# Kernel optimization log

Hardware: AMD Instinct MI355X
Metric: run time of the kernel (lower is better)

## Reference

```python
import math
import jax, jax.numpy as jnp
from jax import lax

D_MODEL = 1024
BATCH = 32
SEQ = 2048
DEPTH = 2

GRID_W = 64
CTX_LEN = 256
MIX_W = D_MODEL
D_FF = 4 * D_MODEL
N_EVEN = (DEPTH + 1) // 2
N_ODD = DEPTH // 2
DEEPNORM_ALPHA = (2.0 * DEPTH) ** 0.25
DEEPNORM_BETA = (8.0 * DEPTH) ** -0.25
LN_EPS = 1e-5
N_MOD = 6

HY_W = MIX_W // 2
HY_SHORT = 3
HY_BANDS = 16
HY_PE_DIM = 2 * HY_BANDS + 1
HY_FFN = 64
HY_DECAY_MIN = -math.log(1e-2) / 1.5
HY_DECAY_MAX = -math.log(1e-2) / 0.3

HEAD_DIM = 64
SWA_HEADS = (MIX_W - HY_W) // HEAD_DIM
SWA_KV_HEADS = 2
SWA_GROUP = SWA_HEADS // SWA_KV_HEADS
WINDOW = 128
SWA_BLOCK = 128
ROPE_BASE = 10000.0

E_HY_COLS = 3 * HY_W
E_Q_COLS = SWA_HEADS * HEAD_DIM
E_KV_COLS = SWA_KV_HEADS * HEAD_DIM
E_IN_COLS = E_HY_COLS + E_Q_COLS + 2 * E_KV_COLS

RW_HEAD = 64
RW_W = MIX_W // 2
RW_HEADS = RW_W // RW_HEAD
RW_DECAY_LORA = 64
RW_AAA_LORA = 64
RW_GATE_LORA = 128
RW_GN_EPS = 64e-5
RW_COLS = 3 * RW_W + 2 * RW_DECAY_LORA + 2 * RW_AAA_LORA + RW_GATE_LORA

DN_HEAD = 128
DN_W = MIX_W - RW_W
DN_HEADS = DN_W // DN_HEAD
DN_SHORT = 3
DN_CHUNK = 64
DN_COLS = 4 * DN_W + 4 * DN_HEADS
O_IN_COLS = RW_COLS + DN_COLS


F32 = jnp.float32


def layer_norm(x, g, b):
    xf = x.astype(F32)
    mu = jnp.mean(xf, -1, keepdims=True)
    var = jnp.mean(jnp.square(xf - mu), -1, keepdims=True)
    return ((xf - mu) * lax.rsqrt(var + LN_EPS) * g + b).astype(x.dtype)


def l2_normalize(t, eps=1e-6):
    tf = t.astype(F32)
    return tf * lax.rsqrt(jnp.sum(tf * tf, -1, keepdims=True) + eps)


def centred_conv(u, w):
    width = w.shape[0]
    pad = width // 2
    L = u.shape[1]
    up = jnp.pad(u, ((0, 0), (pad, pad), (0, 0)))
    out = up[:, 0:L] * w[0]
    for j in range(1, width):
        out = out + up[:, j:j + L] * w[j]
    return out


def sq_relu_mlp(h, w1, w2):
    return jnp.square(jax.nn.relu(h @ w1)) @ w2


def hyena_filters(L, w1, b1, w2, b2, freq, w3, decay):
    t = jnp.arange(L, dtype=F32)
    t_norm = t / max(L - 1, 1)
    bands = jnp.linspace(1e-4, HY_BANDS - 1, HY_BANDS, dtype=F32)
    ang = 2.0 * math.pi * t[:, None] * bands[None, :] / L
    pe = jnp.concatenate([t_norm[:, None], jnp.cos(ang), -jnp.sin(ang)], axis=-1)
    h = jnp.sin(freq * (pe @ w1 + b1))
    h = jnp.sin(freq * (h @ w2 + b2))
    h = (h @ w3) * jnp.exp(-t_norm[:, None] * jnp.abs(decay))
    return h[:, :HY_W], h[:, HY_W:]


def bidir_long_conv(u, h_fwd, h_bwd, bias):
    L = u.shape[1]
    k = jnp.concatenate([h_fwd, jnp.zeros_like(h_fwd[:1]), h_bwd[:0:-1]], axis=0)
    uf = jnp.fft.rfft(u.astype(F32), n=2 * L, axis=1)
    kf = jnp.fft.rfft(k.astype(F32), n=2 * L, axis=0)
    y = jnp.fft.irfft(uf * kf[None], n=2 * L, axis=1)[:, :L]
    return (y + u.astype(F32) * bias).astype(u.dtype)


def hyena_mixer(p, conv_w, w1, b1, w2, b2, freq, w3, decay, bias):
    z = centred_conv(p, conv_w)
    x0, x1, v = jnp.split(z, 3, axis=-1)
    h_f, h_b = hyena_filters(p.shape[1], w1, b1, w2, b2, freq, w3, decay)
    return x0 * bidir_long_conv(x1 * v, h_f, h_b, bias)


def axial_rope(t):
    L = t.shape[1]
    pos = jnp.arange(L, dtype=jnp.int32)
    half = HEAD_DIM // 2
    quarter = half // 2
    inv_freq = ROPE_BASE ** (-jnp.arange(quarter, dtype=F32) / quarter)
    tf = t.astype(F32)

    def rot(u, p):
        ang = p.astype(F32)[:, None] * inv_freq[None, :]
        cos = jnp.cos(ang)[None, :, None, :]
        sin = jnp.sin(ang)[None, :, None, :]
        u1, u2 = u[..., :quarter], u[..., quarter:]
        return jnp.concatenate([u1 * cos - u2 * sin, u1 * sin + u2 * cos], axis=-1)

    out = jnp.concatenate([rot(tf[..., :half], pos // GRID_W), rot(tf[..., half:], pos % GRID_W)], axis=-1)
    return out.astype(t.dtype)


def sink_softmax(s, sink):
    sk = sink.astype(F32)[None, :, :, None, None]
    m = jnp.maximum(jnp.max(s, -1, keepdims=True), sk)
    p = jnp.exp(s - m)
    return p / (jnp.sum(p, -1, keepdims=True) + jnp.exp(sk - m))


def windowed_attention_latent(q, k, v, kc, vc, sink):
    bsz, L = q.shape[0], q.shape[1]
    n_blk = L // SWA_BLOCK
    span = SWA_BLOCK + 2 * WINDOW
    scale = HEAD_DIM ** -0.5
    kp = jnp.pad(k, ((0, 0), (WINDOW, WINDOW), (0, 0), (0, 0)))
    vp = jnp.pad(v, ((0, 0), (WINDOW, WINDOW), (0, 0), (0, 0)))

    def one_block(b):
        start = b * SWA_BLOCK
        qb = lax.dynamic_slice_in_dim(q, start, SWA_BLOCK, axis=1)
        kb = lax.dynamic_slice_in_dim(kp, start, span, axis=1)
        vb = lax.dynamic_slice_in_dim(vp, start, span, axis=1)
        qpos = start + jnp.arange(SWA_BLOCK)
        kpos = start - WINDOW + jnp.arange(span)
        ok = (jnp.abs(qpos[:, None] - kpos[None, :]) <= WINDOW) & (kpos[None, :] >= 0) & (kpos[None, :] < L)
        s_loc = jnp.einsum('bqhgd,bkhd->bhgqk', qb, kb).astype(F32) * scale
        s_loc = jnp.where(ok, s_loc, -jnp.inf)
        s_ctx = jnp.einsum('bqhgd,bchd->bhgqc', qb, kc).astype(F32) * scale
        p = sink_softmax(jnp.concatenate([s_loc, s_ctx], axis=-1), sink).astype(v.dtype)
        return (jnp.einsum('bhgqk,bkhd->bqhgd', p[..., :span], vb)
                + jnp.einsum('bhgqc,bchd->bqhgd', p[..., span:], vc))

    o = lax.map(one_block, jnp.arange(n_blk))
    return jnp.moveaxis(o, 0, 1).reshape(bsz, L, SWA_HEADS * HEAD_DIM)


def context_attention(qc, kc, vc, sink):
    bsz, Lc = qc.shape[0], qc.shape[1]
    s = jnp.einsum('bqhgd,bchd->bhgqc', qc, kc).astype(F32) * (HEAD_DIM ** -0.5)
    p = sink_softmax(s, sink).astype(vc.dtype)
    return jnp.einsum('bhgqc,bchd->bqhgd', p, vc).reshape(bsz, Lc, SWA_HEADS * HEAD_DIM)


def split_swa(p):
    bsz, L = p.shape[0], p.shape[1]
    o1 = E_HY_COLS
    o2 = o1 + E_Q_COLS
    o3 = o2 + E_KV_COLS
    q = p[..., o1:o2].reshape(bsz, L, SWA_HEADS, HEAD_DIM)
    k = p[..., o2:o3].reshape(bsz, L, SWA_KV_HEADS, HEAD_DIM)
    v = p[..., o3:].reshape(bsz, L, SWA_KV_HEADS, HEAD_DIM)
    return q, k, v


def even_mixer(h_lat, h_ctx, w_in, w_out, hy_conv, hy_w1, hy_b1, hy_w2, hy_b2, hy_freq, hy_w3,
               hy_decay, hy_bias, sink, ctx_out):
    bsz, L = h_lat.shape[0], h_lat.shape[1]
    Lc = h_ctx.shape[1]
    p_lat = h_lat @ w_in
    p_ctx = h_ctx @ w_in
    sink_g = sink.reshape(SWA_KV_HEADS, SWA_GROUP)
    q, k, v = split_swa(p_lat)
    qc, kc, vc = split_swa(p_ctx)
    q = axial_rope(q).reshape(bsz, L, SWA_KV_HEADS, SWA_GROUP, HEAD_DIM)
    k = axial_rope(k)
    y_a = hyena_mixer(p_lat[..., :E_HY_COLS], hy_conv, hy_w1, hy_b1, hy_w2, hy_b2, hy_freq, hy_w3,
                      hy_decay, hy_bias)
    y_b = windowed_attention_latent(q, k, v, kc, vc, sink_g)
    y_lat = jnp.concatenate([y_a, y_b], axis=-1) @ w_out
    if not ctx_out:
        return y_lat, None
    yc_a = hyena_mixer(p_ctx[..., :E_HY_COLS], hy_conv, hy_w1, hy_b1, hy_w2, hy_b2, hy_freq, hy_w3,
                       hy_decay, hy_bias)
    yc_b = context_attention(qc.reshape(bsz, Lc, SWA_KV_HEADS, SWA_GROUP, HEAD_DIM), kc, vc, sink_g)
    y_ctx = jnp.concatenate([yc_a, yc_b], axis=-1) @ w_out
    return y_lat, y_ctx


def _heads(t):
    return t.astype(F32).reshape(t.shape[0], t.shape[1], RW_HEADS, RW_HEAD)


def rwkv7_features(p, mu, w0, w2, a0, a2, g2, k_k, k_a):
    bsz, L = p.shape[0], p.shape[1]
    pp = jnp.pad(p, ((0, 0), (1, 1), (0, 0)))
    p = p + mu * (0.5 * (pp[:, :-2] + pp[:, 2:]) - p)
    o1, o2, o3 = RW_W, 2 * RW_W, 3 * RW_W
    o4 = o3 + 2 * RW_DECAY_LORA
    o5 = o4 + 2 * RW_AAA_LORA
    r, k, v = p[..., :o1], p[..., o1:o2], p[..., o2:o3]
    wd = p[..., o3:o4].reshape(bsz, L, 2, RW_DECAY_LORA)
    ad = p[..., o4:o5].reshape(bsz, L, 2, RW_AAA_LORA)
    gd = p[..., o5:]
    w_log = -jax.nn.softplus(-(w0 + jnp.einsum('bldr,drc->bldc', jnp.tanh(wd), w2))) - 0.5
    decay = jnp.exp(-jnp.exp(w_log.astype(F32)))
    a = jax.nn.sigmoid(a0 + jnp.einsum('bldr,drc->bldc', ad, a2))
    g = jax.nn.sigmoid(gd) @ g2
    kk = l2_normalize((k * k_k).reshape(bsz, L, RW_HEADS, RW_HEAD)).reshape(bsz, L, RW_W)
    k_dir = k[:, :, None] * (1.0 + (a - 1.0) * k_a)
    b_dir = kk[:, :, None] * a
    return r, v, g, kk, decay, k_dir, b_dir


def rwkv7_scan(r, decay, k, v, kk, b, s0, reverse):
    def step(S, inp):
        r_t, w_t, k_t, v_t, kk_t, b_t = inp
        sa = jnp.einsum('bhvk,bhk->bhv', S, kk_t)
        S = S * w_t[:, :, None, :] - sa[..., None] * b_t[:, :, None, :] + v_t[..., None] * k_t[:, :, None, :]
        return S, jnp.einsum('bhvk,bhk->bhv', S, r_t)

    xs = tuple(jnp.moveaxis(t, 1, 0) for t in (r, decay, k, v, kk, b))
    S, ys = lax.scan(step, s0, xs, reverse=reverse)
    return jnp.moveaxis(ys, 0, 1), S
# ... rest of the reference not shown
```

## Files before the change

kernel.hip:

```cpp
#include <hip/hip_runtime.h>
#include <hip/hip_cooperative_groups.h>
#include <cstdio>
#include <cstdint>
namespace cg = cooperative_groups;

typedef unsigned short u16;
typedef __attribute__((ext_vector_type(8))) short bf16x8;
typedef __attribute__((ext_vector_type(4))) float f32x4;
typedef __attribute__((ext_vector_type(16))) float f32x16;

#define DEV __device__ __forceinline__

constexpr int NLAT = 65536, NCTX = 8192, NTOK = 73728;
constexpr int PS0 = 2304;
constexpr int PS1 = 4096;
constexpr int DNO = 1920;
constexpr float ALPHA = 1.4142135623730951f;

constexpr size_t OFF_WIN0 = 0;
constexpr size_t OFF_WOUT0 = OFF_WIN0 + (size_t)2304 * 1024 * 2;
constexpr size_t OFF_W1_0 = OFF_WOUT0 + (size_t)1024 * 1024 * 2;
constexpr size_t OFF_W1_1 = OFF_W1_0 + (size_t)4096 * 1024 * 2;
constexpr size_t OFF_W2_0 = OFF_W1_1 + (size_t)4096 * 1024 * 2;
constexpr size_t OFF_W2_1 = OFF_W2_0 + (size_t)4096 * 1024 * 2;
constexpr size_t OFF_WIN1 = OFF_W2_1 + (size_t)4096 * 1024 * 2;
constexpr size_t OFF_WOUT1 = OFF_WIN1 + (size_t)4096 * 1024 * 2;
constexpr size_t OFF_MODV = OFF_WOUT1 + (size_t)1024 * 1024 * 2;
constexpr size_t OFF_KR2048 = OFF_MODV + (size_t)2 * 33 * 6144 * 4;
constexpr size_t OFF_KR256 = OFF_KR2048 + (size_t)512 * 4096 * 2;
constexpr size_t OFF_ROPE = OFF_KR256 + (size_t)512 * 512 * 2;
constexpr size_t OFF_BSUM = OFF_ROPE + 8192;
constexpr size_t OFF_G2T = OFF_BSUM + (size_t)65536 * 16 * 4;
constexpr size_t OFF_BAR = OFF_G2T + (size_t)512 * 128 * 2;
constexpr size_t OFF_X = (size_t)64 << 20;
constexpr size_t OFF_HY = OFF_X + (size_t)NTOK * 1024 * 2;
constexpr size_t OFF_BIG = OFF_HY + (size_t)NTOK * 1024 * 2;
constexpr size_t WS_NEED = OFF_BIG + (size_t)NTOK * 4096 * 2;
static_assert(OFF_BAR + 16384 <= OFF_X, "ws map");
constexpr size_t SO_U = 0;
constexpr size_t SO_X0 = SO_U + (size_t)512 * 32 * 2048 * 2;
constexpr size_t SO_UC = SO_X0 + (size_t)512 * 32 * 2048 * 2;
constexpr size_t SO_X0C = SO_UC + (size_t)512 * 32 * 256 * 2;

struct Params {
  const float *x, *c, *ctx, *c_ctx, *mod_w, *mod_b, *ln_g, *ln_b, *mlp_w1, *mlp_w2, *e_w_in, *e_w_out, *hy_conv,
      *hy_w1, *hy_b1, *hy_w2, *hy_b2, *hy_freq, *hy_w3, *hy_decay, *hy_bias, *attn_sink, *o_w_in, *o_w_out,
      *rw_mu, *rw_w0, *rw_w2, *rw_a0, *rw_a2, *rw_g2, *rw_kk, *rw_ka, *rw_rk, *rw_lnx_g, *rw_lnx_b,
      *dn_conv, *dn_A_log, *dn_dt_bias, *dn_norm_g;
  float* out;
  char* ws;
};

typedef float f32x2_t __attribute__((ext_vector_type(2)));
typedef __bf16 bf16x2_t __attribute__((ext_vector_type(2)));
DEV u16 f2bf(float f) { return __builtin_bit_cast(u16, (__bf16)f); }
DEV float bf2f(u16 h) { return __uint_as_float(((unsigned)h) << 16); }
DEV float bflo(unsigned u) { return __uint_as_float(u << 16); }
DEV float bfhi(unsigned u) { return __uint_as_float(u & 0xffff0000u); }
DEV unsigned pack2(float a, float b) { f32x2_t v = {a, b}; return __builtin_bit_cast(unsigned, __builtin_convertvector(v, bf16x2_t)); }
DEV void unpack8(const uint4& v, float* f) {
  f[0] = bflo(v.x); f[1] = bfhi(v.x); f[2] = bflo(v.y); f[3] = bfhi(v.y);
  f[4] = bflo(v.z); f[5] = bfhi(v.z); f[6] = bflo(v.w); f[7] = bfhi(v.w);
}
DEV uint4 pack8(const float* f) {
  uint4 v; v.x = pack2(f[0], f[1]); v.y = pack2(f[2], f[3]); v.z = pack2(f[4], f[5]); v.w = pack2(f[6], f[7]); return v;
}
DEV int modrow(int r) { return r < NLAT ? (r >> 11) : 32; }
DEV float sigm(float x) { return 1.f / (1.f + __expf(-x)); }
DEV float silu(float x) { return x / (1.f + __expf(-x)); }
DEV float softplus(float x) { return fmaxf(x, 0.f) + __logf(1.f + __expf(-fabsf(x))); }
DEV float fast_tanh(float x) { return 1.f - 2.f / (1.f + __expf(2.f * x)); }
DEV float wave_sum(float v) {
#pragma unroll
  for (int o = 32; o > 0; o >>= 1) v += __shfl_xor(v, o, 64);
  return v;
}

extern __shared__ __attribute__((aligned(16))) char dyn_smem[];
#define LAS __attribute__((address_space(3)))
constexpr int HALF_LDS = 65536;
constexpr int HS_OFF = 2 * HALF_LDS + 2048;
constexpr int LDS_BYTES = HS_OFF + 256;
#define VTID ((int)(threadIdx.x & 255))
#define VHALF ((int)__builtin_amdgcn_readfirstlane((int)(threadIdx.x >> 8)))
#define VBID ((int)(blockIdx.x * 2 + VHALF))
#define VNB ((int)(gridDim.x * 2))
DEV void hsync() {
  LAS unsigned* cnt = (LAS unsigned*)(dyn_smem + HS_OFF) + VHALF * 16;
  asm volatile("s_waitcnt vmcnt(0) lgkmcnt(0)" ::: "memory");
  unsigned tgt = 0u;
  if ((threadIdx.x & 63) == 0) {
    const unsigned old = __hip_atomic_fetch_add(cnt, 1u, __ATOMIC_RELAXED, __HIP_MEMORY_SCOPE_WORKGROUP);
    tgt = (old & ~3u) + 4u;
  }
  tgt = __builtin_amdgcn_readfirstlane(tgt);
  while (__hip_atomic_load(cnt, __ATOMIC_RELAXED, __HIP_MEMORY_SCOPE_WORKGROUP) < tgt) __builtin_amdgcn_s_sleep(0);
  asm volatile("s_waitcnt lgkmcnt(0)" ::: "memory");
}
#define HSYNC() hsync()

DEV void transpose_tile(const float* __restrict__ src, int K, int N, int Npad, u16* __restrict__ dst, int tile,
                               u16* sm) {
  const int tid = VTID;
  const int ntn = Npad >> 6;
  const int tk = tile / ntn, tn = tile - tk * ntn;
  const int n = tid & 63, kq = tid >> 6;
  const int gn = tn * 64 + n;
#pragma unroll 4
  for (int i = 0; i < 16; ++i) {
    int k = kq + 4 * i;
    float v = (gn < N) ? src[(size_t)(tk * 64 + k) * N + gn] : 0.f;
    sm[n * 66 + k] = f2bf(v);
  }
  HSYNC();
  const int n2 = tid >> 2, q = tid & 3;
  const unsigned* s32 = (const unsigned*)sm + (n2 * 66 + q * 16) / 2;
  uint4 a, b;
  a.x = s32[0]; a.y = s32[1]; a.z = s32[2]; a.w = s32[3];
  b.x = s32[4]; b.y = s32[5]; b.z = s32[6]; b.w = s32[7];
  u16* d = dst + (size_t)(tn * 64 + n2) * K + tk * 64 + q * 16;
  *(uint4*)d = a;
  *(uint4*)(d + 8) = b;
  HSYNC();
}

DEV void modv_item(const Params& p, int it, float* sl) {
  const int tid = VTID;
  const int l = it / 288, rem = it % 288, cc = rem / 3, rg = rem % 3;
  for (int idx = tid; idx < 11 * 1024; idx += 256) {
    int r = rg * 11 + (idx >> 10), k = idx & 1023;
    float cv = (r < 32) ? p.c[r * 1024 + k] : p.c_ctx[k];
    sl[idx] = cv / (1.f + expf(-cv));
  }
  HSYNC();
  const int cl = tid & 63, kg = tid >> 6;
  const int col = cc * 64 + cl;
  float acc[11];
#pragma unroll
  for (int r = 0; r < 11; ++r) acc[r] = 0.f;
  const float* w = p.mod_w + (size_t)l * 1024 * 6144 + (size_t)(kg * 256) * 6144 + col;
#pragma unroll 8
  for (int k = 0; k < 256; ++k) {
    float wv = w[(size_t)k * 6144];
#pragma unroll
    for (int r = 0; r < 11; ++r) acc[r] += sl[r * 1024 + kg * 256 + k] * wv;
  }
  HSYNC();
  float* red = sl;
#pragma unroll
  for (int r = 0; r < 11; ++r) red[(kg * 11 + r) * 64 + cl] = acc[r];
  HSYNC();
  for (int idx = tid; idx < 11 * 64; idx += 256) {
    int r = idx >> 6, c2 = idx & 63;
    float v = red[(0 * 11 + r) * 64 + c2] + red[(1 * 11 + r) * 64 + c2] + red[(2 * 11 + r) * 64 + c2] + red[(3 * 11 + r) * 64 + c2];
    int gcol = cc * 64 + c2;
    ((float*)(p.ws + OFF_MODV))[(size_t)(l * 33 + rg * 11 + r) * 6144 + gcol] = v + p.mod_b[l * 6144 + gcol];
  }
  HSYNC();
}

DEV void filter_item(const Params& p, int it, float* sm) {
  const int L = it < 2048 ? 2048 : 256;
  const int t = it < 2048 ? it : it - 2048;
  u16* R = (u16*)(p.ws + (L == 2048 ? OFF_KR2048 : OFF_KR256));
  float* pe = sm; float* h1 = sm + 64; float* h2 = sm + 128;
  const int tid = VTID;
  const float tn = (float)t / (float)(L - 1);
  if (tid < 33) {
    float v;
    if (tid == 0) v = tn;
    else {
      int i = (tid - 1) & 15;
      double band = 1e-4 + (double)i * ((15.0 - 1e-4) / 15.0);
      double ang = 2.0 * 3.14159265358979323846 * (double)t * band / (double)L;
      v = (tid <= 16) ? (float)cos(ang) : (float)(-sin(ang));
    }
    pe[tid] = v;
  }
  HSYNC();
  if (tid < 64) {
    float acc = p.hy_b1[tid];
#pragma unroll 11
    for (int i = 0; i < 33; ++i) acc += pe[i] * p.hy_w1[i * 64 + tid];
    h1[tid] = sinf(p.hy_freq[tid] * acc);
  }
  HSYNC();
  if (tid < 64) {
    float acc = p.hy_b2[tid];
#pragma unroll 16
    for (int i = 0; i < 64; ++i) acc += h1[i] * p.hy_w2[i * 64 + tid];
    h2[tid] = sinf(p.hy_freq[tid] * acc);
  }
  HSYNC();
#pragma unroll 1
  for (int q = 0; q < 4; ++q) {
    int o = tid + 256 * q;
    float acc = 0.f;
#pragma unroll 16
    for (int i = 0; i < 64; ++i) acc += h2[i] * p.hy_w3[i * 1024 + o];
    float val = acc * expf(-tn * fabsf(p.hy_decay[o]));
    if (o < 512) {
      if (t == 0) val += p.hy_bias[o];
      R[(size_t)o * 2 * L + L - t] = f2bf(val);
    } else {
      int c = o - 512;
      if (t >= 1) R[(size_t)c * 2 * L + L + t] = f2bf(val);
      else R[(size_t)c * 2 * L] = 0;
    }
  }
  HSYNC();
}

DEV void phase_prep(const Params& p, char* smem) {
  constexpr int T_IN0 = 16 * 36, T_OUT = 16 * 16, T_W = 16 * 64;
  constexpr int E0 = T_IN0, E1 = E0 + T_OUT, E2 = E1 + T_W, E3 = E2 + T_W, E4 = E3 + T_W, E5 = E4 + T_W,
                E6 = E5 + T_W, E7 = E6 + T_OUT, E8 = E7 + 576, E9 = E8 + 2304, E10 = E9 + 1, E11 = E10 + 16;
  for (int it = VBID; it < E11; it += VNB) {
    if (it >= E10) transpose_tile(p.rw_g2, 128, 512, 512, (u16*)(p.ws + OFF_G2T), it - E10, (u16*)smem);
    else if (it < E0) transpose_tile(p.e_w_in, 1024, 2304, 2304, (u16*)(p.ws + OFF_WIN0), it, (u16*)smem);
    else if (it < E1) transpose_tile(p.e_w_out, 1024, 1024, 1024, (u16*)(p.ws + OFF_WOUT0), it - E0, (u16*)smem);
    else if (it < E2) transpose_tile(p.mlp_w1, 1024, 4096, 4096, (u16*)(p.ws + OFF_W1_0), it - E1, (u16*)smem);
    else if (it < E3) transpose_tile(p.mlp_w1 + (size_t)1024 * 4096, 1024, 4096, 4096, (u16*)(p.ws + OFF_W1_1), it - E2, (u16*)smem);
    else if (it < E4) transpose_tile(p.mlp_w2, 4096, 1024, 1024, (u16*)(p.ws + OFF_W2_0), it - E3, (u16*)smem);
    else if (it < E5) transpose_tile(p.mlp_w2 + (size_t)1024 * 4096, 4096, 1024, 1024, (u16*)(p.ws + OFF_W2_1), it - E4, (u16*)smem);
    else if (it < E6) transpose_tile(p.o_w_in, 1024, 3984, 4096, (u16*)(p.ws + OFF_WIN1), it - E5, (u16*)smem);
    else if (it < E7) transpose_tile(p.o_w_out, 1024, 1024, 1024, (u16*)(p.ws + OFF_WOUT1), it - E6, (u16*)smem);
    else if (it < E8) modv_item(p, it - E7, (float*)smem);
    else if (it < E9) filter_item(p, it - E8, (float*)smem);
    else {
      float2* tab = (float2*)(p.ws + OFF_ROPE);
      for (int q = 0; q < 4; ++q) {
        int e = VTID * 4 + q;
        int pos = e >> 4, i = e & 15;
        float inv = powf(10000.f, -(float)i / 16.f);
        float ang = (float)pos * inv;
        tab[e] = make_float2(cosf(ang), sinf(ang));
      }
    }
  }
}

DEV void phase_init(const Params& p) {
  const float* mv = (const float*)(p.ws + OFF_MODV);
  u16* X = (u16*)(p.ws + OFF_X);
  u16* HM = (u16*)(p.ws + OFF_HY);
  const size_t total = (size_t)NTOK * 128;
  for (size_t i = (size_t)VBID * 256 + VTID; i < total; i += (size_t)VNB * 256) {
    int r = (int)(i >> 7), c8 = (int)(i & 127) * 8;
    const float* src = r < NLAT ? p.x + (size_t)r * 1024 + c8 : p.ctx + (size_t)(r - NLAT) * 1024 + c8;
    float4 v0 = *(const float4*)src, v1 = *(const float4*)(src + 4);
    const float* m = mv + (size_t)modrow(r) * 6144 + c8;
    float4 h0 = *(const float4*)m, h1 = *(const float4*)(m + 4);
    float4 s0 = *(const float4*)(m + 1024), s1 = *(const float4*)(m + 1028);
    float f[8] = {v0.x, v0.y, v0.z, v0.w, v1.x, v1.y, v1.z, v1.w};
    float sh[8] = {h0.x, h0.y, h0.z, h0.w, h1.x, h1.y, h1.z, h1.w};
    float sc[8] = {s0.x, s0.y, s0.z, s0.w, s1.x, s1.y, s1.z, s1.w};
    float g[8];
#pragma unroll
    for (int j = 0; j < 8; ++j) g[j] = f[j] * (1.f + sc[j]) + sh[j];
    *(uint4*)(X + (size_t)r * 1024 + c8) = pack8(f);
    *(uint4*)(HM + (size_t)r * 1024 + c8) = pack8(g);
  }
}

template <int EPI>
DEV void gemm_phase(const u16* __restrict__ A, int lda, const u16* __restrict__ Bt, int K, int M, int N,
                    u16* __restrict__ C, int ldc, const float* __restrict__ gate, char* smem) {
  const int tid = threadIdx.x, lane = tid & 63, wave = tid >> 6;
  const int wm = wave >> 2, wn = wave & 3;
  const int fr = lane & 15, fq = lane >> 4;
  const int tn = N >> 8, tm = M >> 8, tiles = tm * tn;
  const int nk = K >> 6;
  const int drow = wave * 8 + (lane >> 3);
  const int dchunk = (lane & 7) ^ ((drow >> 1) & 7);
  const size_t lda64 = (size_t)lda * 64, ldb64 = (size_t)K * 64;
  const int sw = fr >> 1;
  const bool xcd_order = (gridDim.x & 7) == 0 && (tm & 31) == 0;
  const int mx = tm >> 3;
#define G_COORDS(IT, M0, N0)                                                   \
  {                                                                            \
    int tm_i, tn_i;                                                            \
    if (xcd_order) {                                                           \
      const int x = (IT) & 7, local = (IT) >> 3;                               \
      const int mg = local / (4 * tn), r = local - mg * 4 * tn;                \
      tn_i = r >> 2;                                                           \
      tm_i = x * mx + mg * 4 + (r & 3);                                        \
    } else { tm_i = (IT) / tn; tn_i = (IT) - tm_i * tn; }                      \
    M0 = tm_i << 8; N0 = tn_i << 8;                                            \
  }
  int m0 = 0, n0 = 0;
  const u16* ag = A;
  const u16* bg = Bt;
  bool primed = false;
  for (int it = blockIdx.x; it < tiles; it += gridDim.x) {
    if (!primed) {
      G_COORDS(it, m0, n0)
      ag = A + (size_t)(m0 + drow) * lda + dchunk * 8;
      bg = Bt + (size_t)(n0 + drow) * K + dchunk * 8;
    }
    f32x4 acc[8][4];
#pragma unroll
    for (int i = 0; i < 8; ++i)
#pragma unroll
      for (int j = 0; j < 4; ++j) acc[i][j] = (f32x4){0.f, 0.f, 0.f, 0.f};
#define G_ISSUE(KT, ST)                                                                                  \
  {                                                                                                      \
    const u16* a2 = ag + (KT)*64;                                                                        \
    const u16* b2 = bg + (KT)*64;                                                                        \
    char* la = smem + (ST)*65536 + wave * 1024;                                                          \
    _Pragma("unroll") for (int j = 0; j < 4; ++j) {                                                      \
      __builtin_amdgcn_global_load_lds((const unsigned*)(a2 + j * lda64), (unsigned*)(la + j * 8192), 16, 0, 0);          \
      __builtin_amdgcn_global_load_lds((const unsigned*)(b2 + j * ldb64), (unsigned*)(la + 32768 + j * 8192), 16, 0, 0);  \
    }                                                                                                    \
  }
    if (!primed) G_ISSUE(0, 0)
    for (int kt = 0; kt < nk; ++kt) {
      asm volatile("s_waitcnt vmcnt(0)" ::: "memory");
      __syncthreads();
      if (kt + 1 < nk) G_ISSUE(kt + 1, (kt + 1) & 1)
      const u16* As = (const u16*)(smem + (kt & 1) * 65536);
      const u16* Bs = As + 16384;
#define LDA(i, ks) (*(const bf16x8*)(As + (wm * 128 + (i) * 16 + fr) * 64 + ((((ks) * 4 + fq) ^ sw) * 8)))
#define LDB(j, ks) (*(const bf16x8*)(Bs + (wn * 64 + (j) * 16 + fr) * 64 + ((((ks) * 4 + fq) ^ sw) * 8)))
#define SB __builtin_amdgcn_sched_barrier(0)
#define MFMA_H(R, X0, Y0) acc[R][0] = __builtin_amdgcn_mfma_f32_16x16x32_bf16(X0, Y0, acc[R][0], 0, 0, 0);
#define MFMA_T(R, X0, X1, Y0, Y1, Y2, Y3)                                                  \
  acc[R][1] = __builtin_amdgcn_mfma_f32_16x16x32_bf16(X0, Y1, acc[R][1], 0, 0, 0);         \
  acc[R][2] = __builtin_amdgcn_mfma_f32_16x16x32_bf16(X0, Y2, acc[R][2], 0, 0, 0);         \
  acc[R][3] = __builtin_amdgcn_mfma_f32_16x16x32_bf16(X0, Y3, acc[R][3], 0, 0, 0);         \
  acc[R + 1][0] = __builtin_amdgcn_mfma_f32_16x16x32_bf16(X1, Y0, acc[R + 1][0], 0, 0, 0); \
  acc[R + 1][1] = __builtin_amdgcn_mfma_f32_16x16x32_bf16(X1, Y1, acc[R + 1][1], 0, 0, 0); \
  acc[R + 1][2] = __builtin_amdgcn_mfma_f32_16x16x32_bf16(X1, Y2, acc[R + 1][2], 0, 0, 0); \
  acc[R + 1][3] = __builtin_amdgcn_mfma_f32_16x16x32_bf16(X1, Y3, acc[R + 1][3], 0, 0, 0);
      {
        bf16x8 b0 = LDB(0, 0), b1 = LDB(1, 0), b2 = LDB(2, 0), b3 = LDB(3, 0);
        bf16x8 a0 = LDA(0, 0), a1 = LDA(1, 0);
        bf16x8 n0, n1, c0, c1, c2, c3;
        SB; MFMA_H(0, a0, b0) SB; n0 = LDA(2, 0); n1 = LDA(3, 0); SB; MFMA_T(0, a0, a1, b0, b1, b2, b3) SB;
        MFMA_H(2, n0, b0) SB; a0 = LDA(4, 0); a1 = LDA(5, 0); SB; MFMA_T(2, n0, n1, b0, b1, b2, b3) SB;
        MFMA_H(4, a0, b0) SB; n0 = LDA(6, 0); n1 = LDA(7, 0); SB; MFMA_T(4, a0, a1, b0, b1, b2, b3) SB;
        MFMA_H(6, n0, b0) SB;
        c0 = LDB(0, 1); c1 = LDB(1, 1); c2 = LDB(2, 1); c3 = LDB(3, 1); a0 = LDA(0, 1); a1 = LDA(1, 1);
        SB; MFMA_T(6, n0, n1, b0, b1, b2, b3) SB;
        MFMA_H(0, a0, c0) SB; n0 = LDA(2, 1); n1 = LDA(3, 1); SB; MFMA_T(0, a0, a1, c0, c1, c2, c3) SB;
        MFMA_H(2, n0, c0) SB; a0 = LDA(4, 1); a1 = LDA(5, 1); SB; MFMA_T(2, n0, n1, c0, c1, c2, c3) SB;
        MFMA_H(4, a0, c0) SB; n0 = LDA(6, 1); n1 = LDA(7, 1); SB; MFMA_T(4, a0, a1, c0, c1, c2, c3) SB;
        MFMA_H(6, n0, c0) MFMA_T(6, n0, n1, c0, c1, c2, c3) SB;
      }
#undef LDA
#undef LDB
#undef SB
#undef MFMA_H
#undef MFMA_T
    }
    const int cm0 = m0, cn0 = n0;
    primed = false;
    if (it + (int)gridDim.x < tiles) {
      G_COORDS(it + (int)gridDim.x, m0, n0)
      ag = A + (size_t)(m0 + drow) * lda + dchunk * 8;
      bg = Bt + (size_t)(n0 + drow) * K + dchunk * 8;
      G_ISSUE(0, 0)
      primed = true;
    }
    u16* Cs = (u16*)(smem + 65536);
#pragma unroll 1
    for (int hp = 0; hp < 2; ++hp) {
      asm volatile("s_waitcnt lgkmcnt(0)" ::: "memory");
      __builtin_amdgcn_s_barrier();
      asm volatile("" ::: "memory");
      if (wm == hp) {
#pragma unroll
        for (int i = 0; i < 8; ++i)
#pragma unroll
          for (int j = 0; j < 4; ++j)
#pragma unroll
            for (int e = 0; e < 4; ++e) {
              float v = acc[i][j][e];
              if (EPI == 1) { v = fmaxf(v, 0.f); v = v * v; }
              Cs[(i * 16 + fq * 4 + e) * 264 + wn * 64 + j * 16 + fr] = f2bf(v);
            }
      }
      asm volatile("s_waitcnt lgkmcnt(0)" ::: "memory");
      __builtin_amdgcn_s_barrier();
      asm volatile("" ::: "memory");
#pragma unroll 2
      for (int q = 0; q < 8; ++q) {
        const int chunk = tid + q * 512;
        const int row = chunk >> 5, cc = chunk & 31;
        uint4 cv = *(const uint4*)(Cs + row * 264 + cc * 8);
        const int grow = cm0 + hp * 128 + row;
        u16* dst = C + (size_t)grow * ldc + cn0 + cc * 8;
        if (EPI == 2) {
          float a[8], xo[8], y[8];
          unpack8(cv, a);
          unpack8(*(const uint4*)dst, xo);
          const float* gr = gate + (size_t)modrow(grow) * 6144 + cn0 + cc * 8;
          float4 g0 = *(const float4*)gr, g1 = *(const float4*)(gr + 4);
          float gg[8] = {g0.x, g0.y, g0.z, g0.w, g1.x, g1.y, g1.z, g1.w};
#pragma unroll
          for (int j = 0; j < 8; ++j) y[j] = ALPHA * xo[j] + gg[j] * a[j];
          cv = pack8(y);
        }
        *(uint4*)dst = cv;
      }
    }
    asm volatile("s_waitcnt lgkmcnt(0)" ::: "memory");
    __builtin_amdgcn_s_barrier();
    asm volatile("" ::: "memory");
  }
#undef G_ISSUE
#undef G_COORDS
}

template <bool FINAL>
DEV void ln_phase(const Params& p, int M, const float* __restrict__ g, const float* __restrict__ b,
                         const float* __restrict__ modl  , int shi, int sci) {
  u16* X = (u16*)(p.ws + OFF_X);
  u16* HM = (u16*)(p.ws + OFF_HY);
  const int lane = VTID & 63;
  const int gw = VBID * 4 + (VTID >> 6), nw = VNB * 4;
  uint4 nx0 = make_uint4(0u, 0u, 0u, 0u), nx1 = nx0;
  if (gw < M) {
    nx0 = *(const uint4*)(X + (size_t)gw * 1024 + lane * 8);
    nx1 = *(const uint4*)(X + (size_t)gw * 1024 + 512 + lane * 8);
  }
  for (int row = gw; row < M; row += nw) {
    u16* xr = X + (size_t)row * 1024;
    float f[16];
    unpack8(nx0, f);
    unpack8(nx1, f + 8);
    if (row + nw < M) {
      nx0 = *(const uint4*)(xr + (size_t)nw * 1024 + lane * 8);
      nx1 = *(const uint4*)(xr + (size_t)nw * 1024 + 512 + lane * 8);
    }
    float s = 0.f, q = 0.f;
#pragma unroll
    for (int j = 0; j < 16; ++j) { s += f[j]; q += f[j] * f[j]; }
#pragma unroll
    for (int o = 32; o > 0; o >>= 1) { s += __shfl_xor(s, o, 64); q += __shfl_xor(q, o, 64); }
    const float mu = s * (1.f / 1024.f);
    const float rs = rsqrtf(fmaxf(q * (1.f / 1024.f) - mu * mu, 0.f) + 1e-5f);
#pragma unroll
    for (int j = 0; j < 16; ++j) f[j] -= mu;
#pragma unroll
    for (int hh = 0; hh < 2; ++hh) {
      const int c0 = hh * 512 + lane * 8;
      float y[8];
#pragma unroll
      for (int j = 0; j < 8; ++j) y[j] = f[hh * 8 + j] * rs * g[c0 + j] + b[c0 + j];
      if (FINAL) {
        float* o = p.out + (size_t)row * 1024 + c0;
        *(float4*)o = make_float4(y[0], y[1], y[2], y[3]);
        *(float4*)(o + 4) = make_float4(y[4], y[5], y[6], y[7]);
      } else {
        *(uint4*)(xr + c0) = pack8(y);
        const float* m = modl + (size_t)modrow(row) * 6144;
        float h[8];
#pragma unroll
        for (int j = 0; j < 8; ++j) h[j] = y[j] * (1.f + m[sci * 1024 + c0 + j]) + m[shi * 1024 + c0 + j];
        *(uint4*)(HM + (size_t)row * 1024 + c0) = pack8(h);
      }
    }
  }
}

DEV void hyprep_item(const Params& p, int it, char* smem) {
  u16* su = (u16*)smem;
  u16* sx = su + 64 * 66;
  const u16* P = (const u16*)(p.ws + OFF_BIG);
  const int tid = VTID;
  const int ct = it & 7, st = it >> 3;
  int b, t0, L, rowbase;
  u16 *U, *X0;
  if (st < 1024) { b = st >> 5; t0 = (st & 31) * 64; L = 2048; rowbase = b * 2048;
    U = (u16*)((char*)p.out + SO_U); X0 = (u16*)((char*)p.out + SO_X0); }
  else { int s2 = st - 1024; b = s2 >> 2; t0 = (s2 & 3) * 64; L = 256; rowbase = NLAT + b * 256;
    U = (u16*)((char*)p.out + SO_UC); X0 = (u16*)((char*)p.out + SO_X0C); }
  const int c0 = ct * 64;
  {
    const int t = tid >> 2, cq = tid & 3;
    float z[3][16];
#pragma unroll
    for (int g = 0; g < 3; ++g)
#pragma unroll
      for (int j = 0; j < 16; ++j) z[g][j] = 0.f;
#pragma unroll
    for (int tap = 0; tap < 3; ++tap) {
      const int tt = t0 + t + tap - 1;
      if (tt >= 0 && tt < L) {
#pragma unroll
        for (int g = 0; g < 3; ++g) {
          const int col = g * 512 + c0 + cq * 16;
          const u16* src = P + (size_t)(rowbase + tt) * PS0 + col;
          float f[16];
          unpack8(*(const uint4*)src, f);
          unpack8(*(const uint4*)(src + 8), f + 8);
          const float* w = p.hy_conv + tap * 1536 + col;
#pragma unroll
          for (int j = 0; j < 16; ++j) z[g][j] += f[j] * w[j];
        }
      }
    }
#pragma unroll
    for (int j = 0; j < 16; ++j) {
      su[t * 66 + cq * 16 + j] = f2bf(z[1][j] * z[2][j]);
      sx[t * 66 + cq * 16 + j] = f2bf(z[0][j]);
    }
  }
  HSYNC();
  {
    const int c = tid >> 2, tq = tid & 3;
    unsigned wu[8], wx[8];
#pragma unroll
    for (int j = 0; j < 8; ++j) {
      wu[j] = (unsigned)su[(tq * 16 + 2 * j) * 66 + c] | ((unsigned)su[(tq * 16 + 2 * j + 1) * 66 + c] << 16);
      wx[j] = (unsigned)sx[(tq * 16 + 2 * j) * 66 + c] | ((unsigned)sx[(tq * 16 + 2 * j + 1) * 66 + c] << 16);
    }
    const size_t o = ((size_t)(c0 + c) * 32 + b) * L + t0 + tq * 16;
    *(uint4*)(U + o) = make_uint4(wu[0], wu[1], wu[2], wu[3]);
    *(uint4*)(U + o + 8) = make_uint4(wu[4], wu[5], wu[6], wu[7]);
    *(uint4*)(X0 + o) = make_uint4(wx[0], wx[1], wx[2], wx[3]);
    *(uint4*)(X0 + o + 8) = make_uint4(wx[4], wx[5], wx[6], wx[7]);
  }
  HSYNC();
}

DEV void rope_item(const Params& p, int it) {
  u16* P = (u16*)(p.ws + OFF_BIG);
  const float2* tab = (const float2*)(p.ws + OFF_ROPE);
  const int task = it * 256 + VTID;
  const int row = task / 40, rem = task - row * 40;
  const int head = rem >> 2, pr = rem & 3;
  const int d0 = (pr >> 1) * 32 + (pr & 1) * 8;
  const int t = row & 2047;
  const int posc = (pr >> 1) ? (t & 63) : (t >> 6);
  const int fi0 = (pr & 1) * 8;
  u16* ptr = P + (size_t)row * PS0 + 1536 + head * 64 + d0;
  float u1[8], u2[8], o1[8], o2[8];
  unpack8(*(const uint4*)ptr, u1);
  unpack8(*(const uint4*)(ptr + 16), u2);
#pragma unroll
  for (int j = 0; j < 8; ++j) {
    float2 cs = tab[posc * 16 + fi0 + j];
    o1[j] = u1[j] * cs.x - u2[j] * cs.y;
    o2[j] = u1[j] * cs.y + u2[j] * cs.x;
  }
  *(uint4*)ptr = pack8(o1);
  *(uint4*)(ptr + 16) = pack8(o2);
}

DEV void phase_hyprep_rope(const Params& p, char* smem) {
  constexpr int NH = 9216, NR = 10240;
  for (int it = VBID; it < NH + NR; it += VNB) {
    if (it < NH) hyprep_item(p, it, smem);
    else rope_item(p, it - NH);
  }
}

template <int L, int NT>
DEV void conv_item(const Params& p, int c, int th, char* smem) {
  const u16* R = (const u16*)(p.ws + (L == 2048 ? OFF_KR2048 : OFF_KR256)) + (size_t)c * 2 * L;
  const u16* U = (const u16*)((const char*)p.out + (L == 2048 ? SO_U : SO_UC));
  const u16* X0 = (const u16*)((const char*)p.out + (L == 2048 ? SO_X0 : SO_X0C));
  u16* Y = (u16*)(p.ws + OFF_HY);
  u16* Rs0 = (u16*)smem;
  u16* Rs1 = Rs0 + 2 * L + 8;
  const int tid = VTID, lane = tid & 63, wave = tid >> 6;
  for (int i = tid; i < 2 * L; i += 256) {
    Rs0[i] = R[i];
    Rs1[i] = (i + 1 < 2 * L) ? R[i + 1] : (u16)0;
  }
  HSYNC();
  const int r = lane & 31, h = lane >> 5;
  const char* lanebase = (r & 1) ? (const char*)Rs1 + 2 * (8 * h - r + L - 1) : (const char*)Rs0 + 2 * (8 * h - r + L);
  const u16* Ub = U + ((size_t)c * 32 + r) * L + 8 * h;
  const int tw0 = th * 1024 + wave * NT * 32;
  f32x16 acc[NT];
#pragma unroll
  for (int i = 0; i < NT; ++i)
#pragma unroll
    for (int e = 0; e < 16; ++e) acc[i][e] = 0.f;
  uint4 nb = *(const uint4*)Ub;
  for (int st = 0; st < L / 16; ++st) {
    uint4 cur = nb;
    if (st + 1 < L / 16) nb = *(const uint4*)(Ub + (st + 1) * 16);
    bf16x8 bfrag = *(bf16x8*)&cur;
#pragma unroll
    for (int i = 0; i < NT; ++i) {
      const unsigned* ap = (const unsigned*)(lanebase + 2 * (st * 16 - (tw0 + i * 32)));
      uint4 av = make_uint4(ap[0], ap[1], ap[2], ap[3]);
      acc[i] = __builtin_amdgcn_mfma_f32_32x32x16_bf16(*(bf16x8*)&av, bfrag, acc[i], 0, 0, 0);
    }
  }
  const int rowbase = (L == 2048) ? r * 2048 : NLAT + r * 256;
#pragma unroll
  for (int i = 0; i < NT; ++i) {
#pragma unroll
    for (int g4 = 0; g4 < 4; ++g4) {
      const int tt = tw0 + i * 32 + 8 * g4 + 4 * h;
      uint2 xv = *(const uint2*)(X0 + ((size_t)c * 32 + r) * L + tt);
      float x0[4] = {bflo(xv.x), bfhi(xv.x), bflo(xv.y), bfhi(xv.y)};
#pragma unroll
      for (int e = 0; e < 4; ++e) Y[(size_t)(rowbase + tt + e) * 1024 + c] = f2bf(acc[i][g4 * 4 + e] * x0[e]);
    }
  }
  HSYNC();
}

DEV void attn_item(const Params& p, int b, int hq, int qb, bool isctx, char* smem) {
  const u16* P = (const u16*)(p.ws + OFF_BIG);
  u16* Y = (u16*)(p.ws + OFF_HY);
  u16* Ks = (u16*)smem;
  u16* Vt = Ks + 64 * 72;
  const int tid = VTID, lane = tid & 63, wave = tid >> 6;
  const int nq = lane & 15, quad = lane >> 4;
  const int qrow = (isctx ? NLAT + b * 256 : b * 2048) + qb * 64 + wave * 16 + nq;
  const int qpos = qb * 64 + wave * 16 + nq;
  const int hkv = hq >> 2;
  const int kcol = 2048 + hkv * 64, vcol = 2176 + hkv * 64;
  bf16x8 qf[2];
#pragma unroll
  for (int ks = 0; ks < 2; ++ks)
    qf[ks] = *(const bf16x8*)(P + (size_t)qrow * PS0 + 1536 + hq * 64 + ks * 32 + quad * 8);
  float m = p.attn_sink[hq];
  float lsum = (quad == 0) ? 1.f : 0.f;
  f32x4 oacc[4];
#pragma unroll
  for (int n = 0; n < 4; ++n) oacc[n] = (f32x4){0.f, 0.f, 0.f, 0.f};
  const int nloc = isctx ? 0 : 5;
  for (int ti = 0; ti < nloc + 4; ++ti) {
    int krow0, k0 = 0;
    bool masked;
    if (ti < nloc) {
      k0 = qb * 64 - 128 + ti * 64;
      if (k0 < 0 || k0 >= 2048) continue;
      krow0 = b * 2048 + k0; masked = true;
    } else { krow0 = NLAT + b * 256 + (ti - nloc) * 64; masked = false; }
    HSYNC();
    {
      const int key = tid >> 2, part = tid & 3;
      const u16* kp = P + (size_t)(krow0 + key) * PS0 + kcol + part * 16;
      const u16* vp = P + (size_t)(krow0 + key) * PS0 + vcol + part * 16;
      uint4 k0v = *(const uint4*)kp, k1v = *(const uint4*)(kp + 8);
      uint4 v0v = *(const uint4*)vp, v1v = *(const uint4*)(vp + 8);
      *(uint4*)(Ks + key * 72 + part * 16) = k0v;
      *(uint4*)(Ks + key * 72 + part * 16 + 8) = k1v;
      unsigned vw[8] = {v0v.x, v0v.y, v0v.z, v0v.w, v1v.x, v1v.y, v1v.z, v1v.w};
#pragma unroll
      for (int j = 0; j < 8; ++j) {
        Vt[(part * 16 + 2 * j) * 72 + key] = (u16)(vw[j] & 0xffffu);
        Vt[(part * 16 + 2 * j + 1) * 72 + key] = (u16)(vw[j] >> 16);
      }
    }
    HSYNC();
    f32x4 s[4];
#pragma unroll
    for (int n = 0; n < 4; ++n) {
      s[n] = (f32x4){0.f, 0.f, 0.f, 0.f};
#pragma unroll
      for (int ks = 0; ks < 2; ++ks) {
        bf16x8 kf = *(const bf16x8*)(Ks + (n * 16 + nq) * 72 + ks * 32 + quad * 8);
        s[n] = __builtin_amdgcn_mfma_f32_16x16x32_bf16(kf, qf[ks], s[n], 0, 0, 0);
      }
    }
    float mx = -1e30f;
#pragma unroll
    for (int n = 0; n < 4; ++n)
#pragma unroll
      for (int e = 0; e < 4; ++e) {
        float v = s[n][e] * 0.125f;
        if (masked) {
          int kpos = k0 + n * 16 + quad * 4 + e;
          int d = qpos - kpos;
          if (d > 128 || d < -128) v = -1e30f;
        }
        s[n][e] = v;
        mx = fmaxf(mx, v);
      }
    mx = fmaxf(mx, __shfl_xor(mx, 16, 64));
    mx = fmaxf(mx, __shfl_xor(mx, 32, 64));
    const float mn = fmaxf(m, mx);
    const float al = __expf(m - mn);
    m = mn;
    float ps = 0.f;
#pragma unroll
    for (int n = 0; n < 4; ++n)
#pragma unroll
      for (int e = 0; e < 4; ++e) { float pv = __expf(s[n][e] - mn); s[n][e] = pv; ps += pv; }
    lsum = lsum * al + ps;
#pragma unroll
    for (int n = 0; n < 4; ++n)
#pragma unroll
      for (int e = 0; e < 4; ++e) oacc[n][e] *= al;
#pragma unroll
    for (int hh = 0; hh < 2; ++hh) {
      uint4 pw;
      pw.x = pack2(s[2 * hh][0], s[2 * hh][1]); pw.y = pack2(s[2 * hh][2], s[2 * hh][3]);
      pw.z = pack2(s[2 * hh + 1][0], s[2 * hh + 1][1]); pw.w = pack2(s[2 * hh + 1][2], s[2 * hh + 1][3]);
      bf16x8 pb = *(bf16x8*)&pw;
#pragma unroll
      for (int n = 0; n < 4; ++n) {
        const u16* vr = Vt + (n * 16 + nq) * 72 + quad * 4;
        uint2 va = *(const uint2*)(vr + (2 * hh) * 16);
        uint2 vb = *(const uint2*)(vr + (2 * hh + 1) * 16);
        uint4 vv = make_uint4(va.x, va.y, vb.x, vb.y);
        oacc[n] = __builtin_amdgcn_mfma_f32_16x16x32_bf16(*(bf16x8*)&vv, pb, oacc[n], 0, 0, 0);
      }
    }
  }
  lsum += __shfl_xor(lsum, 16, 64);
  lsum += __shfl_xor(lsum, 32, 64);
  const float inv = 1.f / lsum;
  u16* yo = Y + (size_t)qrow * 1024 + 512 + hq * 64 + quad * 4;
#pragma unroll
  for (int n = 0; n < 4; ++n) {
    uint2 w;
    w.x = pack2(oacc[n][0] * inv, oacc[n][1] * inv);
    w.y = pack2(oacc[n][2] * inv, oacc[n][3] * inv);
    *(uint2*)(yo + n * 16) = w;
  }
  HSYNC();
}

DEV void phase_conv_attn(const Params& p, char* smem) {
  constexpr int N0 = 1024, N1 = N0 + 512, N2 = N1 + 8192, N3 = N2 + 1024;
#pragma unroll 1
  for (int it = VBID; it < N0; it += VNB) conv_item<2048, 8>(p, it >> 1, it & 1, smem);
  __builtin_amdgcn_sched_barrier(0);
#pragma unroll 1
  for (int it = VBID; it < N3; it += VNB) {
    if (it < N0) continue;
    if (it < N1) conv_item<256, 2>(p, it - N0, 0, smem);
  }
  __builtin_amdgcn_sched_barrier(0);
#pragma unroll 1
  for (int it = VBID; it < N3; it += VNB) {
    if (it < N1) continue;
    if (it < N2) { int a = it - N1; attn_item(p, a >> 8, (a >> 5) & 7, a & 31, false, smem); }
    else { int a = it - N2; attn_item(p, a >> 5, (a >> 2) & 7, a & 3, true, smem); }
  }
}

DEV void lds_wave_sync() {
  asm volatile("s_waitcnt lgkmcnt(0)" ::: "memory");
  __builtin_amdgcn_wave_barrier();
}

DEV void rwkv_item(const Params& p, int ri, char* smem) {
  const u16* P = (const u16*)(p.ws + OFF_BIG);
  u16* O4 = (u16*)p.out;
  float* BS = (float*)(p.ws + OFF_BSUM);
  const int tid0 = VTID;
  const int wp0 = tid0 >> 7;
  const int cid = ri * 2 + wp0;
  const int b = cid >> 4, d = (cid >> 3) & 1, h = cid & 7;
  f32x4 S[4][2];
#pragma unroll
  for (int i = 0; i < 4; ++i)
#pragma unroll
    for (int j = 0; j < 2; ++j) S[i][j] = (f32x4){0.f, 0.f, 0.f, 0.f};
  uint4 bw[2][4];
  float l0[4];
  {
    const int lane = tid0 & 63, wi = (tid0 >> 6) & 1, fr = lane & 15, fq = lane >> 4;
    const float* wsrc = (wi == 0 ? p.rw_w2 : p.rw_a2) + (size_t)d * 64 * 512 + h * 64;
    const float* bsrc = (wi == 0 ? p.rw_w0 : p.rw_a0) + d * 512 + h * 64;
#pragma unroll
    for (int nt = 0; nt < 4; ++nt) {
      l0[nt] = bsrc[nt * 16 + fr];
#pragma unroll
      for (int ks = 0; ks < 2; ++ks) {
        __builtin_amdgcn_sched_barrier(0);
        float f[8];
        const float* wp_ = wsrc + (size_t)(ks * 32 + fq * 8) * 512 + nt * 16 + fr;
#pragma unroll
        for (int j = 0; j < 8; ++j) f[j] = wp_[j * 512];
        bw[ks][nt] = pack8(f);
      }
    }
  }
  uint4 pre[5][3];
#define RW_LOAD(CI)                                                                                 \
  {                                                                                                 \
    const int seg_ = (CI) < 16 ? 0 : 1;                                                             \
    const int ch_ = seg_ ? (CI)-16 : (CI);                                                          \
    const int Ls_ = seg_ ? 2048 : 256;                                                              \
    const int rb_ = seg_ ? b * 2048 : NLAT + b * 256;                                               \
    const int sidx_ = ch_ * 16 + stt;                                                               \
    const int t_ = d == 0 ? sidx_ : Ls_ - 1 - sidx_;                                                \
    const u16* prow_ = P + (size_t)(rb_ + t_) * PS1 + spart * 8;                                    \
    _Pragma("unroll") for (int g = 0; g < 5; ++g) {                                                 \
      const int col_ = g < 3 ? g * 512 + h * 64 : (g == 3 ? 1536 + d * 64 : 1664 + d * 64);         \
      _Pragma("unroll") for (int tap = 0; tap < 3; ++tap) {                                         \
        const int tt_ = t_ + tap - 1;                                                               \
        if (tt_ >= 0 && tt_ < Ls_) pre[g][tap] = *(const uint4*)(prow_ + (ptrdiff_t)(tap - 1) * PS1 + col_); \
        else pre[g][tap] = make_uint4(0u, 0u, 0u, 0u);                                              \
      }                                                                                             \
    }                                                                                               \
  }
  {
    const int pt = tid0 & 127, stt = pt >> 3, spart = pt & 7;
    RW_LOAD(0)
  }
  for (int cidx = 0; cidx < 144; ++cidx) {
    asm volatile("" ::: "memory");
    int tid = tid0;
    asm volatile("" : "+v"(tid));
    const int lane = tid & 63, wave = tid >> 6, wp = wave >> 1, wi = wave & 1, pt = tid & 127;
    const int fr = lane & 15, fq = lane >> 4, stt = pt >> 3, spart = pt & 7;
    const int seg = cidx < 16 ? 0 : 1;
    const int ch = seg ? cidx - 16 : cidx;
    const int Ls = seg ? 2048 : 256;
    char* base = smem + wp * 32768;
    u16* RK = (u16*)base;
    u16* KD = RK + 1152;
    u16* KK = KD + 1152;
    u16* AB = KK + 1152;
    u16* VT = AB + 1152;
    float* LW = (float*)(base + 11264);
    u16* TW = (u16*)(base + 15360);
    u16* AD = TW + 1152;
    u16* BgCT = (u16*)(base + 19968);
    u16* KgCT = BgCT + 1024;
    float* gC = (float*)(base + 24064);
    float* Amat = (float*)(base + 24320) + wi * 256;
    u16* Tinv = (u16*)(base + 26368) + wi * 256;
    u16* BG = (u16*)(base + 27392);
    {
      const int o = stt * 72 + spart * 8;
#pragma unroll
      for (int g = 0; g < 5; ++g) {
        __builtin_amdgcn_sched_barrier(0);
        const int col = g < 3 ? g * 512 + h * 64 : (g == 3 ? 1536 + d * 64 : 1664 + d * 64);
        float pc[8], pp[8], pn[8], v[8];
        unpack8(pre[g][1], pc); unpack8(pre[g][0], pp); unpack8(pre[g][2], pn);
        const float* mu = p.rw_mu + col + spart * 8;
        float4 m0 = *(const float4*)mu, m1 = *(const float4*)(mu + 4);
        const float mm[8] = {m0.x, m0.y, m0.z, m0.w, m1.x, m1.y, m1.z, m1.w};
#pragma unroll
        for (int j = 0; j < 8; ++j) v[j] = pc[j] + mm[j] * (0.5f * (pp[j] + pn[j]) - pc[j]);
        if (g == 0) *(uint4*)(RK + o) = pack8(v);
        else if (g == 1) {
          *(uint4*)(KD + o) = pack8(v);
          const float* kkw = p.rw_kk + h * 64 + spart * 8;
          float kkv[8];
          float ss = 0.f;
#pragma unroll
          for (int j = 0; j < 8; ++j) { kkv[j] = v[j] * kkw[j]; ss += kkv[j] * kkv[j]; }
          ss += __shfl_xor(ss, 1, 64); ss += __shfl_xor(ss, 2, 64); ss += __shfl_xor(ss, 4, 64);
          const float inv = rsqrtf(ss + 1e-6f);
#pragma unroll
          for (int j = 0; j < 8; ++j) kkv[j] *= inv;
          *(uint4*)(KK + o) = pack8(kkv);
        } else if (g == 2) {
#pragma unroll
          for (int j = 0; j < 8; ++j) VT[(spart * 8 + j) * 16 + stt] = f2bf(v[j]);
        } else if (g == 3) {
#pragma unroll
          for (int j = 0; j < 8; ++j) v[j] = fast_tanh(v[j]);
          *(uint4*)(TW + o) = pack8(v);
        } else *(uint4*)(AD + o) = pack8(v);
      }
    }
    HSYNC();
    if (cidx + 1 < 144) RW_LOAD(cidx + 1)
    {
      const u16* IN = wi == 0 ? TW : AD;
      bf16x8 af0 = *(const bf16x8*)(IN + fr * 72 + fq * 8);
      bf16x8 af1 = *(const bf16x8*)(IN + fr * 72 + 32 + fq * 8);
#pragma unroll
      for (int nt = 0; nt < 4; ++nt) {
        f32x4 o4 = (f32x4){0.f, 0.f, 0.f, 0.f};
        o4 = __builtin_amdgcn_mfma_f32_16x16x32_bf16(af0, *(bf16x8*)&bw[0][nt], o4, 0, 0, 0);
        o4 = __builtin_amdgcn_mfma_f32_16x16x32_bf16(af1, *(bf16x8*)&bw[1][nt], o4, 0, 0, 0);
#pragma unroll
        for (int e = 0; e < 4; ++e) {
          const float prev = l0[nt] + o4[e];
          const int t = fq * 4 + e, c = nt * 16 + fr;
          if (wi == 0) LW[t * 64 + c] = -__expf(-softplus(-prev) - 0.5f);
          else AB[t * 72 + c] = f2bf(sigm(prev));
        }
      }
    }
    HSYNC();
    {
      const int c = lane;
      float cum = 0.f;
      if (wi == 0) {
#pragma unroll 4
        for (int t = 0; t < 16; ++t) {
          const float lw = LW[t * 64 + c];
          const float gp = __expf(cum);
          cum += lw;
          const float gi = __expf(-cum);
// ... 684 lines not shown
```

Measured before the change: 7.731 ms.

## Stage conv input chunks through LDS with coalesced loads; use fast reciprocal in activations

The long-convolution MFMA loop no longer has each lane read its own strided 16-byte global fragment. The block now loads 256-token chunks of the 32-channel input with coalesced vector loads, writes them into padded LDS, and prefetches the next chunk into registers. Separately, sigmoid, SiLU and tanh use the hardware rcp approximation instead of an IEEE division. This adds two block syncs per chunk and more LDS use, and slightly lowers activation precision.

New measurement: 7.675 ms. No clear change (-0.7%).

```diff
diff --git a/kernel.hip b/kernel.hip
--- a/kernel.hip
+++ b/kernel.hip
@@ -66,10 +66,10 @@
   uint4 v; v.x = pack2(f[0], f[1]); v.y = pack2(f[2], f[3]); v.z = pack2(f[4], f[5]); v.w = pack2(f[6], f[7]); return v;
 }
 DEV int modrow(int r) { return r < NLAT ? (r >> 11) : 32; }
-DEV float sigm(float x) { return 1.f / (1.f + __expf(-x)); }
-DEV float silu(float x) { return x / (1.f + __expf(-x)); }
+DEV float sigm(float x) { return __builtin_amdgcn_rcpf(1.f + __expf(-x)); }
+DEV float silu(float x) { return x * __builtin_amdgcn_rcpf(1.f + __expf(-x)); }
 DEV float softplus(float x) { return fmaxf(x, 0.f) + __logf(1.f + __expf(-fabsf(x))); }
-DEV float fast_tanh(float x) { return 1.f - 2.f / (1.f + __expf(2.f * x)); }
+DEV float fast_tanh(float x) { return 1.f - 2.f * __builtin_amdgcn_rcpf(1.f + __expf(2.f * x)); }
 DEV float wave_sum(float v) {
 #pragma unroll
   for (int o = 32; o > 0; o >>= 1) v += __shfl_xor(v, o, 64);
@@ -573,23 +573,37 @@
   HSYNC();
   const int r = lane & 31, h = lane >> 5;
   const char* lanebase = (r & 1) ? (const char*)Rs1 + 2 * (8 * h - r + L - 1) : (const char*)Rs0 + 2 * (8 * h - r + L);
-  const u16* Ub = U + ((size_t)c * 32 + r) * L + 8 * h;
   const int tw0 = th * 1024 + wave * NT * 32;
   f32x16 acc[NT];
 #pragma unroll
   for (int i = 0; i < NT; ++i)
 #pragma unroll
     for (int e = 0; e < 16; ++e) acc[i][e] = 0.f;
-  uint4 nb = *(const uint4*)Ub;
-  for (int st = 0; st < L / 16; ++st) {
-    uint4 cur = nb;
-    if (st + 1 < L / 16) nb = *(const uint4*)(Ub + (st + 1) * 16);
-    bf16x8 bfrag = *(bf16x8*)&cur;
-#pragma unroll
-    for (int i = 0; i < NT; ++i) {
-      const unsigned* ap = (const unsigned*)(lanebase + 2 * (st * 16 - (tw0 + i * 32)));
-      uint4 av = make_uint4(ap[0], ap[1], ap[2], ap[3]);
-      acc[i] = __builtin_amdgcn_mfma_f32_32x32x16_bf16(*(bf16x8*)&av, bfrag, acc[i], 0, 0, 0);
+  u16* UC = Rs1 + 2 * L + 8;
+  const u16* Ug = U + (size_t)c * 32 * L;
+  const u16* ug0 = Ug + (size_t)(tid >> 5) * L + (tid & 31) * 8;
+  u16* uc0 = UC + (tid >> 5) * 264 + (tid & 31) * 8;
+  uint4 stg0 = *(const uint4*)(ug0), stg1 = *(const uint4*)(ug0 + (size_t)8 * L);
+  uint4 stg2 = *(const uint4*)(ug0 + (size_t)16 * L), stg3 = *(const uint4*)(ug0 + (size_t)24 * L);
+  for (int chk = 0; chk < L / 256; ++chk) {
+    HSYNC();
+    *(uint4*)(uc0) = stg0; *(uint4*)(uc0 + 8 * 264) = stg1; *(uint4*)(uc0 + 16 * 264) = stg2; *(uint4*)(uc0 + 24 * 264) = stg3;
+    HSYNC();
+    if (chk + 1 < L / 256) {
+      const u16* un = ug0 + (chk + 1) * 256;
+      stg0 = *(const uint4*)(un); stg1 = *(const uint4*)(un + (size_t)8 * L);
+      stg2 = *(const uint4*)(un + (size_t)16 * L); stg3 = *(const uint4*)(un + (size_t)24 * L);
+    }
+#pragma unroll 4
+    for (int s2 = 0; s2 < 16; ++s2) {
+      const int st = chk * 16 + s2;
+      bf16x8 bfrag = *(const bf16x8*)(UC + r * 264 + s2 * 16 + 8 * h);
+#pragma unroll
+      for (int i = 0; i < NT; ++i) {
+        const unsigned* ap = (const unsigned*)(lanebase + 2 * (st * 16 - (tw0 + i * 32)));
+        uint4 av = make_uint4(ap[0], ap[1], ap[2], ap[3]);
+        acc[i] = __builtin_amdgcn_mfma_f32_32x32x16_bf16(*(bf16x8*)&av, bfrag, acc[i], 0, 0, 0);
+      }
     }
   }
   const int rowbase = (L == 2048) ? r * 2048 : NLAT + r * 256;
```
